# Kernel optimization log

Hardware: AMD Instinct MI355X
Metric: run time of the kernel (lower is better)

The kernel has to match this reference:

```python
import jax, jax.numpy as jnp
from jax import lax

D_MODEL = 1024
BATCH = 2
SEQ = 8192
DEPTH = 4
DEC_BATCH = 32
DEC_SEQ = 16
PAST_LEN = 1024

CHUNK = 64
Q_BLOCK = 128
N_MIXERS = 3
N_LAYERS_A = (DEPTH + 2) // 3
N_LAYERS_B = (DEPTH + 1) // 3
N_LAYERS_C = DEPTH // 3
EPS = 1e-6
MLA_HEADS = 16
MLA_Q_LORA = 512
MLA_KV_LORA = 256
MLA_NOPE = 64
MLA_ROPE = 32
MLA_V = 64
ROPE_BASE = 10000.0
MLA_SCALE = (MLA_NOPE + MLA_ROPE) ** -0.5
CMLP_CHUNK = 128
CMLP_WIDTH = 2048
CMLP_GROUPS = 8
DSA_HEADS = 16
DSA_HEAD_DIM = 64
DSA_SCALE = DSA_HEAD_DIM ** -0.5
IDX_HEADS = 8
IDX_DIM = 64
IDX_SCALE = IDX_DIM ** -0.5
TOPK_MAX = 256
D_FF = -(-8 * D_MODEL // (3 * 256)) * 256


def rmsnorm(x, g):
    xf = x.astype(jnp.float32)
    y = xf * lax.rsqrt(jnp.mean(xf * xf, axis=-1, keepdims=True) + EPS)
    return (y * g.astype(jnp.float32)).astype(x.dtype)


def layernorm(x, g, b):
    xf = x.astype(jnp.float32)
    mu = jnp.mean(xf, axis=-1, keepdims=True)
    xc = xf - mu
    y = xc * lax.rsqrt(jnp.mean(xc * xc, axis=-1, keepdims=True) + EPS)
    return (y * g.astype(jnp.float32) + b.astype(jnp.float32)).astype(x.dtype)


def rope(x, pos):
    half = x.shape[-1] // 2
    inv = ROPE_BASE ** (-jnp.arange(half, dtype=jnp.float32) / half)
    ang = pos.astype(jnp.float32)[:, None] * inv[None, :]
    ang = ang.reshape(ang.shape[:1] + (1,) * (x.ndim - 3) + (half,))
    cos, sin = jnp.cos(ang), jnp.sin(ang)
    x1, x2 = x[..., :half].astype(jnp.float32), x[..., half:].astype(jnp.float32)
    return jnp.concatenate([x1 * cos - x2 * sin, x1 * sin + x2 * cos], axis=-1).astype(x.dtype)


def chunk_mask(q_pos, k_pos):
    return (k_pos[None, :] // CHUNK) <= (q_pos[:, None] // CHUNK)


def to_blocks(a):
    b, s = a.shape[:2]
    return jnp.moveaxis(a.reshape((b, s // Q_BLOCK, Q_BLOCK) + a.shape[2:]), 1, 0)


def from_blocks(a):
    a = jnp.moveaxis(a, 0, 1)
    return a.reshape((a.shape[0], a.shape[1] * a.shape[2]) + a.shape[3:])


def swiglu(h, w_in, w_out):
    gu = h @ w_in
    return (jax.nn.silu(gu[..., :D_FF]) * gu[..., D_FF:]) @ w_out


def mla_project(h, pos, w_dq, g_q, w_uq, w_dkv, g_kv, w_ukv):
    c_q = rmsnorm(h @ w_dq, g_q)
    q = jnp.einsum('bsc,chd->bshd', c_q, w_uq)
    q_rope = rope(q[..., MLA_NOPE:], pos)
    q_lat = jnp.einsum('bshn,chn->bshc', q[..., :MLA_NOPE], w_ukv[..., :MLA_NOPE])
    kv = h @ w_dkv
    c_kv = rmsnorm(kv[..., :MLA_KV_LORA], g_kv)
    k_rope = rope(kv[..., MLA_KV_LORA:], pos)
    return q_lat, q_rope, c_kv, k_rope


def mla_attend(q_lat, q_rope, c_kv, k_rope, mask):
    s = (jnp.einsum('bqhc,bkc->bhqk', q_lat, c_kv)
         + jnp.einsum('bqhr,bkr->bhqk', q_rope, k_rope)).astype(jnp.float32) * MLA_SCALE
    p = jax.nn.softmax(jnp.where(mask, s, -jnp.inf), axis=-1).astype(c_kv.dtype)
    return jnp.einsum('bhqk,bkc->bqhc', p, c_kv)


def mla_output(out_lat, w_ukv, w_o):
    v = jnp.einsum('bqhc,chv->bqhv', out_lat, w_ukv[..., MLA_NOPE:])
    return v.reshape(v.shape[:2] + (MLA_HEADS * MLA_V,)) @ w_o


def mla_prompt(h, pos, w_dq, g_q, w_uq, w_dkv, g_kv, w_ukv, w_o):
    q_lat, q_rope, c_kv, k_rope = mla_project(h, pos, w_dq, g_q, w_uq, w_dkv, g_kv, w_ukv)
    nb = h.shape[1] // Q_BLOCK

    def blk(args):
        ql, qr, b0 = args
        q_pos = b0 * Q_BLOCK + jnp.arange(Q_BLOCK)
        return mla_attend(ql, qr, c_kv, k_rope, chunk_mask(q_pos, pos))

    out_lat = from_blocks(lax.map(blk, (to_blocks(q_lat), to_blocks(q_rope), jnp.arange(nb))))
    return mla_output(out_lat, w_ukv, w_o), c_kv, k_rope


def mla_sample(h, pos, c_cache, kr_cache, w_dq, g_q, w_uq, w_dkv, g_kv, w_ukv, w_o):
    q_lat, q_rope, c_new, kr_new = mla_project(h, pos, w_dq, g_q, w_uq, w_dkv, g_kv, w_ukv)
    c_all = jnp.concatenate([c_cache, c_new], axis=1)
    kr_all = jnp.concatenate([kr_cache, kr_new], axis=1)
    mask = jnp.ones((h.shape[1], c_all.shape[1]), dtype=bool)
    out_lat = mla_attend(q_lat, q_rope, c_all, kr_all, mask)
    return mla_output(out_lat, w_ukv, w_o), c_new, kr_new


def chunk_mlp_mix(h, w_in, ln_g, ln_b, w_s, b_s, w_out):
    b, s, _ = h.shape
    n = min(s, CMLP_CHUNK)
    uv = jax.nn.gelu(h @ w_in, approximate=False)
    u = uv[..., :CMLP_WIDTH]
    v = layernorm(uv[..., CMLP_WIDTH:], ln_g, ln_b)
    vg = v.reshape(b, s // n, n, CMLP_GROUPS, CMLP_WIDTH // CMLP_GROUPS)
    w = jnp.tril(w_s[:, :n, :n])
    mixed = jnp.einsum('gts,bcsgd->bctgd', w, vg) + b_s[:, :n].T[:, :, None]
    return (u * mixed.reshape(b, s, CMLP_WIDTH)) @ w_out, v


def dsa_project(h, w_qkv, w_qidx, w_kidx, g_kidx, w_widx):
    b, s, _ = h.shape
    qkv = (h @ w_qkv).reshape(b, s, 3, DSA_HEADS, DSA_HEAD_DIM)
    q_idx = (h @ w_qidx).reshape(b, s, IDX_HEADS, IDX_DIM)
    k_idx = rmsnorm(h @ w_kidx, g_kidx)
    w_idx = (h @ w_widx) * (IDX_HEADS ** -0.5)
    return qkv[:, :, 0], qkv[:, :, 1], qkv[:, :, 2], q_idx, k_idx, w_idx


def dsa_attend(q, q_idx, w_idx, k, v, k_idx, mask, topk):
    logits = jnp.einsum('bqhd,bld->bqhl', q_idx, k_idx).astype(jnp.float32) * IDX_SCALE
    score = jnp.einsum('bqh,bqhl->bql', w_idx.astype(jnp.float32), jax.nn.relu(logits))
    score = jnp.where(mask, score, -jnp.inf)
    sel_score, idx = lax.top_k(score, topk)
    valid = jnp.isfinite(sel_score)
    gather = jax.vmap(lambda kb, ib: kb[ib])
    k_sel, v_sel = gather(k, idx), gather(v, idx)
    s = jnp.einsum('bqhd,bqkhd->bhqk', q, k_sel).astype(jnp.float32) * DSA_SCALE
    p = jax.nn.softmax(jnp.where(valid[:, None], s, -jnp.inf), axis=-1).astype(v.dtype)
    return jnp.einsum('bhqk,bqkhd->bqhd', p, v_sel)


def dsa_output(out, w_o):
    return out.reshape(out.shape[:2] + (DSA_HEADS * DSA_HEAD_DIM,)) @ w_o


def dsa_prompt(h, pos, w_qkv, w_o, w_qidx, w_kidx, g_kidx, w_widx):
    q, k, v, q_idx, k_idx, w_idx = dsa_project(h, w_qkv, w_qidx, w_kidx, g_kidx, w_widx)
    seq = h.shape[1]
    topk = min(TOPK_MAX, seq // 4)

    def blk(args):
        qb, qib, wib, b0 = args
        q_pos = b0 * Q_BLOCK + jnp.arange(Q_BLOCK)
        return dsa_attend(qb, qib, wib, k, v, k_idx, chunk_mask(q_pos, pos), topk)

    out = from_blocks(lax.map(blk, (to_blocks(q), to_blocks(q_idx), to_blocks(w_idx),
                                    jnp.arange(seq // Q_BLOCK))))
    return dsa_output(out, w_o), k, v, k_idx


def dsa_sample(h, k_cache, v_cache, kidx_cache, w_qkv, w_o, w_qidx, w_kidx, g_kidx, w_widx):
    q, k_new, v_new, q_idx, kidx_new, w_idx = dsa_project(h, w_qkv, w_qidx, w_kidx, g_kidx, w_widx)
    k_all = jnp.concatenate([k_cache, k_new], axis=1)
    v_all = jnp.concatenate([v_cache, v_new], axis=1)
    kidx_all = jnp.concatenate([kidx_cache, kidx_new], axis=1)
    n_keys = k_all.shape[1]
    mask = jnp.ones((h.shape[1], n_keys), dtype=bool)
    out = dsa_attend(q, q_idx, w_idx, k_all, v_all, kidx_all, mask, min(TOPK_MAX, n_keys // 4))
    return dsa_output(out, w_o), k_new, v_new, kidx_new


def setup_inputs(seed: int = 0) -> dict:
    key = jax.random.key(seed)
    ks = iter(jax.random.split(key, 64))

    def nrm(shape, scale=1.0):
        return jax.random.normal(next(ks), shape, jnp.float32) * scale

    def gain(shape):
        return 1.0 + 0.05 * nrm(shape)

    NA, NB, NC, D = N_LAYERS_A, N_LAYERS_B, N_LAYERS_C, D_MODEL
    return {
        'x_prompt': nrm((BATCH, SEQ, D)),
        'x_sample': nrm((DEC_BATCH, DEC_SEQ, D)),
        'cache_mla_ckv': nrm((NA, DEC_BATCH, PAST_LEN, MLA_KV_LORA)),
        'cache_mla_krope': nrm((NA, DEC_BATCH, PAST_LEN, MLA_ROPE)),
        'cache_dsa_k': nrm((NC, DEC_BATCH, PAST_LEN, DSA_HEADS, DSA_HEAD_DIM)),
        'cache_dsa_v': nrm((NC, DEC_BATCH, PAST_LEN, DSA_HEADS, DSA_HEAD_DIM)),
        'cache_dsa_kidx': nrm((NC, DEC_BATCH, PAST_LEN, IDX_DIM)),
        'norm_mix': gain((DEPTH, D)),
        'norm_ffn': gain((DEPTH, D)),
        'norm_final': gain((D,)),
        'mla_w_dq': nrm((NA, D, MLA_Q_LORA), D ** -0.5),
        'mla_g_q': gain((NA, MLA_Q_LORA)),
        'mla_w_uq': nrm((NA, MLA_Q_LORA, MLA_HEADS, MLA_NOPE + MLA_ROPE), MLA_Q_LORA ** -0.5),
        'mla_w_dkv': nrm((NA, D, MLA_KV_LORA + MLA_ROPE), D ** -0.5),
        'mla_g_kv': gain((NA, MLA_KV_LORA)),
        'mla_w_ukv': nrm((NA, MLA_KV_LORA, MLA_HEADS, MLA_NOPE + MLA_V), MLA_KV_LORA ** -0.5),
        'mla_w_o': nrm((NA, MLA_HEADS * MLA_V, D), (MLA_HEADS * MLA_V) ** -0.5),
        'cmlp_w_in': nrm((NB, D, 2 * CMLP_WIDTH), D ** -0.5),
        'cmlp_ln_g': gain((NB, CMLP_WIDTH)),
        'cmlp_ln_b': nrm((NB, CMLP_WIDTH), 0.02),
        'cmlp_w_s': nrm((NB, CMLP_GROUPS, CMLP_CHUNK, CMLP_CHUNK), CMLP_CHUNK ** -0.5),
        'cmlp_b_s': gain((NB, CMLP_GROUPS, CMLP_CHUNK)),
        'cmlp_w_out': nrm((NB, CMLP_WIDTH, D), CMLP_WIDTH ** -0.5),
        'dsa_w_qkv': nrm((NC, D, 3 * DSA_HEADS * DSA_HEAD_DIM), D ** -0.5),
        'dsa_w_o': nrm((NC, DSA_HEADS * DSA_HEAD_DIM, D), (DSA_HEADS * DSA_HEAD_DIM) ** -0.5),
        'dsa_w_qidx': nrm((NC, D, IDX_HEADS * IDX_DIM), D ** -0.5),
        'dsa_w_kidx': nrm((NC, D, IDX_DIM), D ** -0.5),
        'dsa_g_kidx': gain((NC, IDX_DIM)),
        'dsa_w_widx': nrm((NC, D, IDX_HEADS), D ** -0.5),
        'ffn_w_in': nrm((DEPTH, D, 2 * D_FF), D ** -0.5),
        'ffn_w_out': nrm((DEPTH, D_FF, D), D_FF ** -0.5),
    }


def reference(x_prompt, x_sample, cache_mla_ckv, cache_mla_krope, cache_dsa_k, cache_dsa_v, cache_dsa_kidx,
              norm_mix, norm_ffn, norm_final,
# ... rest of the reference not shown
```

## Files before the change

### kernel.hip

```cpp
#include <hip/hip_runtime.h>
#include <hip/hip_cooperative_groups.h>
#include <cstdio>
#include <cstring>
#include <cmath>
namespace cg = cooperative_groups;

typedef unsigned short bf16_t;
using bf16x8 = __attribute__((ext_vector_type(8))) short;
using f32x16 = __attribute__((ext_vector_type(16))) float;
using f32x2v = __attribute__((ext_vector_type(2))) float;
using bf2v = __attribute__((ext_vector_type(2))) __bf16;
#define DI __device__ __forceinline__
#define MFMA32(a, b, c) __builtin_amdgcn_mfma_f32_32x32x16_bf16((a), (b), (c), 0, 0, 0)

constexpr int TP = 16384, TS = 512, T = TP + TS;
constexpr int NT = 512;
constexpr int SPAD = 1088, NKS = 1040;
constexpr int KROWS = TP + 32 * SPAD;
constexpr int DFF = 2816;
constexpr float LOG2E = 1.4426950408889634f;
constexpr float EPS = 1e-6f;

constexpr size_t OFF_X = 0;
constexpr size_t OFF_H = OFF_X + (size_t)T * 1024 * 4;
// ... 406 lines not shown
    {
      float4 g = *(const float4*)(gkv + lane * 4);
      float4 o = make_float4(c0.x * r2 * g.x, c0.y * r2 * g.y, c0.z * r2 * g.z, c0.w * r2 * g.w);
      float* op = (row < TP) ? p.out + O_CKVP + ((size_t)j * TP + row) * 256 : p.out + O_CKVS + ((size_t)j * TS + (row - TP)) * 256;
      *(float4*)(op + lane * 4) = o;
      uint2 pk; pk.x = pack2(o.x, o.y); pk.y = pack2(o.z, o.w);
      *(uint2*)(CKV + (size_t)rm * 256 + lane * 4) = pk;
    }
    if (lane < 16) {
      float x1 = rr[768 + lane], x2 = rr[784 + lane];
      int pos = tokpos(row);
      float2 cs = *(const float2*)(rope + ((size_t)pos * 16 + lane) * 2);
      float o1 = x1 * cs.x - x2 * cs.y, o2 = x1 * cs.y + x2 * cs.x;
      float* op = (row < TP) ? p.out + O_KRP + ((size_t)j * TP + row) * 32 : p.out + O_KRS + ((size_t)j * TS + (row - TP)) * 32;
      op[lane] = o1; op[16 + lane] = o2;
      KR[(size_t)rm * 32 + lane] = tobf(o1); KR[(size_t)rm * 32 + 16 + lane] = tobf(o2);
    }
  }
}

DI void dsa_rowops(PREF p, int bid, int nblk, int wv) {
  const int lane = ltid(wv) & 63, w = ltid(wv) >> 6;
  unsigned char* R = p.ws + OFF_R;
  const float* KIR = (const float*)(R + D_KIR);
  bf16_t* KI = (bf16_t*)(R + D_KI);
  const float* g = p.in[27];
  for (int row = bid * 8 + w; row < T; row += nblk * 8) {
    float v = KIR[(size_t)row * 64 + lane];
    float ss = wave_sum(v * v, lane);
    float r = rsqrtf(ss * (1.f / 64.f) + EPS);
    float o = v * r * g[lane];
    if (row < TP) p.out[O_DIP + (size_t)row * 64 + lane] = o; else p.out[O_DIS + (size_t)(row - TP) * 64 + lane] = o;
    KI[(size_t)rowmap(row) * 64 + lane] = tobf(o);
  }
}

DI void cmlp_ln_rows(PREF p, int bid, int nblk, int wv) {
  const int lane = ltid(wv) & 63, w = ltid(wv) >> 6;
  unsigned char* R = p.ws + OFF_R;
  const bf16_t* VR = (const bf16_t*)(R + C_VR);
  bf16_t* VLN = (bf16_t*)(R + C_VLN);
  const float* g = p.in[18]; const float* bb = p.in[19];
  for (int row = bid * 8 + w; row < T; row += nblk * 8) {
    float x[32];
    float sum = 0.f;
#pragma unroll
    for (int c = 0; c < 4; ++c) {
      uint4 u = *(const uint4*)(VR + (size_t)row * 2048 + c * 512 + lane * 8);
      x[c * 8 + 0] = bflo(u.x); x[c * 8 + 1] = bfhi(u.x); x[c * 8 + 2] = bflo(u.y); x[c * 8 + 3] = bfhi(u.y);
      x[c * 8 + 4] = bflo(u.z); x[c * 8 + 5] = bfhi(u.z); x[c * 8 + 6] = bflo(u.w); x[c * 8 + 7] = bfhi(u.w);
    }
#pragma unroll
    for (int i = 0; i < 32; ++i) sum += x[i];
    sum = wave_sum(sum, lane);
    float mu = sum * (1.f / 2048.f);
    float vs = 0.f;
#pragma unroll
    for (int i = 0; i < 32; ++i) { x[i] -= mu; vs += x[i] * x[i]; }
    vs = wave_sum(vs, lane);
    float r = rsqrtf(vs * (1.f / 2048.f) + EPS);
#pragma unroll
    for (int c = 0; c < 4; ++c) {
      int col = c * 512 + lane * 8;
      float y[8];
#pragma unroll
      for (int q = 0; q < 2; ++q) {
        float4 gg = *(const float4*)(g + col + q * 4), b4 = *(const float4*)(bb + col + q * 4);
        y[q * 4 + 0] = x[c * 8 + q * 4 + 0] * r * gg.x + b4.x; y[q * 4 + 1] = x[c * 8 + q * 4 + 1] * r * gg.y + b4.y;
        y[q * 4 + 2] = x[c * 8 + q * 4 + 2] * r * gg.z + b4.z; y[q * 4 + 3] = x[c * 8 + q * 4 + 3] * r * gg.w + b4.w;
      }
      uint4 pk; pk.x = pack2(y[0], y[1]); pk.y = pack2(y[2], y[3]); pk.z = pack2(y[4], y[5]); pk.w = pack2(y[6], y[7]);
      *(uint4*)(VLN + (size_t)row * 2048 + col) = pk;
      if (row >= TP) {
        float* o = p.out + O_CVS + (size_t)(row - TP) * 2048 + col;
        *(float4*)o = make_float4(y[0], y[1], y[2], y[3]); *(float4*)(o + 4) = make_float4(y[4], y[5], y[6], y[7]);
      }
    }
  }
}

DI void cmlp_mix_phase(PREF p, unsigned char* smem, int bid, int nblk, int wv) {
  const int tid = ltid(wv), lane = tid & 63, w = tid >> 6, wm = w >> 2, wn = w & 3, lr = lane & 31, lh = lane >> 5;
  unsigned char* R = p.ws + OFF_R;
  const bf16_t* U = (const bf16_t*)(R + C_U);
  const bf16_t* VLN = (const bf16_t*)(R + C_VLN);
  bf16_t* G = (bf16_t*)(R + C_G);
  const bf16_t* WT = (const bf16_t*)(p.ws + OFF_W) + W_TRIL;
  const float* bs = p.in[21];
  bf16_t* As = (bf16_t*)smem;
  bf16_t* Bs = As + 128 * 136;
  for (int u = bid; u < 1024; u += nblk) {
    const int g = u & 7, ch = u >> 3;
    const int col0 = g * 256;
#pragma unroll 2
    for (int i = 0; i < 4; ++i) {
      int v = tid + i * NT; int r = v >> 4, c = (v & 15) * 8;
      *(uint4*)(As + r * 136 + c) = *(const uint4*)(WT + ((size_t)g * 128 + r) * 128 + c);
    }
#pragma unroll 2
    for (int i = 0; i < 8; ++i) {
      int v = tid + i * NT; int s = v >> 5, c = (v & 31) * 8;
      uint4 x = *(const uint4*)(VLN + ((size_t)ch * 128 + s) * 2048 + col0 + c);
      Bs[(c + 0) * 136 + s] = (bf16_t)(x.x & 0xffff); Bs[(c + 1) * 136 + s] = (bf16_t)(x.x >> 16);
      Bs[(c + 2) * 136 + s] = (bf16_t)(x.y & 0xffff); Bs[(c + 3) * 136 + s] = (bf16_t)(x.y >> 16);
      Bs[(c + 4) * 136 + s] = (bf16_t)(x.z & 0xffff); Bs[(c + 5) * 136 + s] = (bf16_t)(x.z >> 16);
      Bs[(c + 6) * 136 + s] = (bf16_t)(x.w & 0xffff); Bs[(c + 7) * 136 + s] = (bf16_t)(x.w >> 16);
    }
    __syncthreads();
    f32x16 acc[2][2];
#pragma unroll
    for (int a = 0; a < 2; ++a)
#pragma unroll
      for (int b = 0; b < 2; ++b)
#pragma unroll
        for (int i = 0; i < 16; ++i) acc[a][b][i] = 0.f;
    const bf16_t* Asb = As + (wm * 64 + lr) * 136 + lh * 8;
    const bf16_t* Bsb = Bs + (wn * 64 + lr) * 136 + lh * 8;
    const int ns = (wm + 1) * 4;
    for (int s = 0; s < ns; ++s) {
      bf16x8 a0 = *(const bf16x8*)(Asb + s * 16);
      bf16x8 a1 = *(const bf16x8*)(Asb + 32 * 136 + s * 16);
      bf16x8 b0 = *(const bf16x8*)(Bsb + s * 16);
      bf16x8 b1 = *(const bf16x8*)(Bsb + 32 * 136 + s * 16);
      acc[0][0] = MFMA32(a0, b0, acc[0][0]);
      acc[0][1] = MFMA32(a0, b1, acc[0][1]);
      acc[1][0] = MFMA32(a1, b0, acc[1][0]);
      acc[1][1] = MFMA32(a1, b1, acc[1][1]);
    }
#pragma unroll
    for (int mi = 0; mi < 2; ++mi)
#pragma unroll
      for (int ni = 0; ni < 2; ++ni)
#pragma unroll
        for (int i = 0; i < 16; ++i) {
          int t = wm * 64 + mi * 32 + crow(i, lh);
          int col = col0 + wn * 64 + ni * 32 + lr;
          size_t off = ((size_t)ch * 128 + t) * 2048 + col;
          float mixed = acc[mi][ni][i] + bs[g * 128 + t];
          G[off] = tobf(frombf(U[off]) * mixed);
        }
    __syncthreads();
  }
  const float* wsf = p.in[20];
  for (int e = bid * NT + tid; e < TS * 2048; e += nblk * NT) {
    int row = e >> 11, col = e & 2047, b = row >> 4, t = row & 15, g = col >> 8;
    float a = bs[g * 128 + t];
    for (int s = 0; s <= t; ++s) a += wsf[((size_t)g * 128 + t) * 128 + s] * frombf(VLN[((size_t)TP + b * 16 + s) * 2048 + col]);
    size_t off = ((size_t)TP + row) * 2048 + col;
    G[off] = tobf(frombf(U[off]) * a);
  }
}

template <int DQK, bool IS_MLA, bool MASKED>
DI void attn_unit(const bf16_t* __restrict__ Qp, int ldq, int nq,
                  const bf16_t* __restrict__ Kp, int ldk, const bf16_t* __restrict__ KRp,
                  const bf16_t* __restrict__ Vtp, int ldv,
                  int nkt, int nkt_w, int nkeys, const unsigned* __restrict__ BMp,
                  bf16_t* __restrict__ AOp, unsigned char* smem_half, int wv) {
  constexpr int KS = DQK + 8;
  constexpr int VS = 68;
  constexpr int NQS = DQK / 16;
  const int tid = ltid(wv) & 255, lane = tid & 63, w = tid >> 6, lr = lane & 31, lh = lane >> 5;
  bf16_t* Ks = (bf16_t*)smem_half;
  bf16_t* Vs = Ks + 2 * 64 * KS;
  const bool q_ok = (w * 32 + lr) < nq;
  const int qrow = q_ok ? (w * 32 + lr) : 0;
  bf16x8 qf[NQS];
#pragma unroll
  for (int s = 0; s < NQS; ++s) qf[s] = *(const bf16x8*)(Qp + (size_t)qrow * ldq + s * 16 + lh * 8);
  f32x16 oacc[2];
#pragma unroll
  for (int d = 0; d < 2; ++d)
#pragma unroll
    for (int i = 0; i < 16; ++i) oacc[d][i] = 0.f;
  float m_run = -INFINITY, l_run = 0.f;
  const int kkey = tid >> 3, kc = (tid & 7) * 8;
  const int rkey = tid >> 2, rc = (tid & 3) * 8;
  const int vd = tid >> 3, vk = (tid & 7) * 8;
  uint4 rk[2], rr, rv[2];
  rr = make_uint4(0, 0, 0, 0);
  uint2 bm_next = make_uint2(0xffffffffu, 0xffffffffu), bm_cur = bm_next;
  auto gload = [&](int kt) {
    const int key0 = kt * 64;
#pragma unroll
    for (int i = 0; i < 2; ++i) rk[i] = *(const uint4*)(Kp + (size_t)(key0 + kkey + 32 * i) * ldk + kc);
    if constexpr (IS_MLA) rr = *(const uint4*)(KRp + (size_t)(key0 + rkey) * 32 + rc);
#pragma unroll
    for (int i = 0; i < 2; ++i) rv[i] = *(const uint4*)(Vtp + (size_t)(vd + 32 * i) * ldv + key0 + vk);
    if constexpr (MASKED) { if (BMp) bm_next = *(const uint2*)(BMp + (size_t)qrow * 256 + kt * 2); }
  };
  auto sstore = [&](int buf) {
    bf16_t* Kb = Ks + buf * 64 * KS; bf16_t* Vb = Vs + buf * 64 * VS;
#pragma unroll
    for (int i = 0; i < 2; ++i) *(uint4*)(Kb + (kkey + 32 * i) * KS + kc) = rk[i];
    if constexpr (IS_MLA) *(uint4*)(Kb + rkey * KS + 64 + rc) = rr;
#pragma unroll
    for (int i = 0; i < 2; ++i) {
      uint2 lo = make_uint2(rv[i].x, rv[i].y), hi = make_uint2(rv[i].z, rv[i].w);
      *(uint2*)(Vb + (vd + 32 * i) * VS + vk) = lo;
      *(uint2*)(Vb + (vd + 32 * i) * VS + vk + 4) = hi;
    }
  };
  __syncthreads();
  gload(0); sstore(0); bm_cur = bm_next;
  __syncthreads();
  for (int kt = 0; kt < nkt; ++kt) {
    const int buf = kt & 1;
    if (kt + 1 < nkt) gload(kt + 1);
    if (kt < nkt_w) {
      const bf16_t* Kb = Ks + buf * 64 * KS; const bf16_t* Vb = Vs + buf * 64 * VS;
      const uint2 bmw = bm_cur;
      f32x16 sacc[2];
#pragma unroll
      for (int mt = 0; mt < 2; ++mt) {
#pragma unroll
        for (int i = 0; i < 16; ++i) sacc[mt][i] = 0.f;
#pragma unroll
        for (int s = 0; s < NQS; ++s) {
          bf16x8 kf = *(const bf16x8*)(Kb + (mt * 32 + lr) * KS + s * 16 + lh * 8);
          sacc[mt] = MFMA32(kf, qf[s], sacc[mt]);
        }
      }
      float mx = -INFINITY;
#pragma unroll
      for (int mt = 0; mt < 2; ++mt) {
        const unsigned wbits = mt ? bmw.y : bmw.x;
#pragma unroll
        for (int i = 0; i < 16; ++i) {
          if constexpr (MASKED) {
            const int kin = crow(i, lh);
            const int key = kt * 64 + mt * 32 + kin;
            bool ok = (key < nkeys) && ((wbits >> kin) & 1u);
            sacc[mt][i] = ok ? sacc[mt][i] : -INFINITY;
          }
          mx = fmaxf(mx, sacc[mt][i]);
        }
      }
      mx = fmaxf(mx, shflx(mx, 32, lane));
      const float m_new = fmaxf(m_run, mx);
      const float m_safe = (m_new == -INFINITY) ? 0.f : m_new;
      const float alpha = __builtin_amdgcn_exp2f(m_run - m_safe);
      const bool changed = m_new > m_run;
      m_run = m_new;
      float ls = 0.f;
#pragma unroll
      for (int mt = 0; mt < 2; ++mt)
#pragma unroll
        for (int i = 0; i < 16; ++i) { float pv = __builtin_amdgcn_exp2f(sacc[mt][i] - m_safe); sacc[mt][i] = pv; ls += pv; }
      l_run = l_run * alpha + ls;
      if (__builtin_amdgcn_ballot_w64(changed) != 0ull) {
#pragma unroll
        for (int d = 0; d < 2; ++d)
#pragma unroll
          for (int i = 0; i < 16; ++i) oacc[d][i] *= alpha;
      }
#pragma unroll
      for (int mt = 0; mt < 2; ++mt)
#pragma unroll
        for (int s = 0; s < 2; ++s) {
          uint4 pp;
          pp.x = pack2(sacc[mt][8 * s + 0], sacc[mt][8 * s + 1]);
          pp.y = pack2(sacc[mt][8 * s + 2], sacc[mt][8 * s + 3]);
          pp.z = pack2(sacc[mt][8 * s + 4], sacc[mt][8 * s + 5]);
          pp.w = pack2(sacc[mt][8 * s + 6], sacc[mt][8 * s + 7]);
          bf16x8 pf = __builtin_bit_cast(bf16x8, pp);
#pragma unroll
          for (int dt = 0; dt < 2; ++dt) {
            const bf16_t* vrow = Vb + (dt * 32 + lr) * VS + mt * 32 + 16 * s + 4 * lh;
            uint2 lo = *(const uint2*)(vrow), hi = *(const uint2*)(vrow + 8);
            uint4 vv = make_uint4(lo.x, lo.y, hi.x, hi.y);
            bf16x8 vf = __builtin_bit_cast(bf16x8, vv);
            oacc[dt] = MFMA32(vf, pf, oacc[dt]);
          }
        }
    }
    if (kt + 1 < nkt) { sstore(buf ^ 1); bm_cur = bm_next; }
    __syncthreads();
  }
  if (nkt_w > 0) {
    float lt = l_run + shflx(l_run, 32, lane);
    float inv = lt > 0.f ? 1.f / lt : 0.f;
    if (q_ok) {
      bf16_t* orow = AOp + (size_t)(w * 32 + lr) * 1024;
#pragma unroll
      for (int dt = 0; dt < 2; ++dt)
#pragma unroll
        for (int g = 0; g < 4; ++g) {
          uint2 pk;
          pk.x = pack2(oacc[dt][4 * g] * inv, oacc[dt][4 * g + 1] * inv);
          pk.y = pack2(oacc[dt][4 * g + 2] * inv, oacc[dt][4 * g + 3] * inv);
          *(uint2*)(orow + dt * 32 + 8 * g + 4 * lh) = pk;
        }
    }
  }
}


DI int snake_idx(int i, int bid, int nblk) { return i * nblk + ((i & 1) ? (nblk - 1 - bid) : bid); }

template <bool IS_MLA>
DI void attn_phase(PREF p, unsigned char* smem, int bid, int nblk, int wv) {
  unsigned char* R = p.ws + OFF_R;
  const int tl = ltid(wv);
  const int hf = tl >> 8, w = (tl >> 6) & 3;
  unsigned char* smh = smem + hf * 45056;
  const int total = 1024 + 256;
  for (int i = 0; i * nblk < total; ++i) {
    int pu = snake_idx(i, bid, nblk);
    if (pu >= total) continue;
    if constexpr (IS_MLA) {
      const bf16_t* Q = (const bf16_t*)(R + R_Q); const bf16_t* KN = (const bf16_t*)(R + R_KN);
      const bf16_t* KR = (const bf16_t*)(R + R_KR); const bf16_t* VT = (const bf16_t*)(R + R_VT);
      bf16_t* AO = (bf16_t*)(R + R_RAW);
      if (pu < 1024) {
        int qt = 63 - (pu >> 4), bh = (pu & 15) * 2 + hf, b = bh >> 4, h = bh & 15;
        int q0 = b * 8192 + qt * 128;
        attn_unit<96, true, false>(Q + (size_t)q0 * 1536 + h * 96, 1536, 128,
                            KN + (size_t)(b * 8192) * 1024 + h * 64, 1024, KR + (size_t)(b * 8192) * 32,
                            VT + (size_t)((b * 16 + h) * 64) * 8192, 8192,
                            2 * qt + 2, 2 * qt + 1 + (w >> 1), 1 << 30, nullptr,
                            AO + (size_t)q0 * 1024 + h * 64, smh, wv);
      } else {
        int u = (pu - 1024) * 2 + hf, b = u >> 4, h = u & 15;
        int q0 = TP + b * 16;
        attn_unit<96, true, true>(Q + (size_t)q0 * 1536 + h * 96, 1536, 16,
                            KN + (size_t)(TP + b * SPAD) * 1024 + h * 64, 1024, KR + (size_t)(TP + b * SPAD) * 32,
                            VT + (size_t)TP * 1024 + (size_t)((b * 16 + h) * 64) * SPAD, SPAD,
                            17, (w == 0) ? 17 : 0, NKS, nullptr,
                            AO + (size_t)q0 * 1024 + h * 64, smh, wv);
      }
    } else {
      const bf16_t* Q = (const bf16_t*)(R + D_Q); const bf16_t* KK = (const bf16_t*)(R + D_K);
      const bf16_t* VT = (const bf16_t*)(R + D_VT); const unsigned* BM = (const unsigned*)(R + D_BM);
      bf16_t* AO = (bf16_t*)(R + D_AO);
      if (pu < 1024) {
        int qt = 63 - (pu >> 4), bh = (pu & 15) * 2 + hf, b = bh >> 4, h = bh & 15;
        int q0 = b * 8192 + qt * 128;
        attn_unit<64, false, true>(Q + (size_t)q0 * 1024 + h * 64, 1024, 128,
                             KK + (size_t)(b * 8192) * 1024 + h * 64, 1024, nullptr,
                             VT + (size_t)((b * 16 + h) * 64) * 8192, 8192,
                             2 * qt + 2, 2 * qt + 1 + (w >> 1), 1 << 30, BM + (size_t)q0 * 256,
                             AO + (size_t)q0 * 1024 + h * 64, smh, wv);
      } else {
        int u = (pu - 1024) * 2 + hf, b = u >> 4, h = u & 15;
        int q0 = TP + b * 16;
        attn_unit<64, false, true>(Q + (size_t)q0 * 1024 + h * 64, 1024, 16,
                             KK + (size_t)(TP + b * SPAD) * 1024 + h * 64, 1024, nullptr,
                             VT + (size_t)TP * 1024 + (size_t)((b * 16 + h) * 64) * SPAD, SPAD,
                             17, (w == 0) ? 17 : 0, NKS, BM + (size_t)q0 * 256,
                             AO + (size_t)q0 * 1024 + h * 64, smh, wv);
      }
    }
  }
}

constexpr int CAP = 128;
DI int score_bin(float s) {
  unsigned u = __float_as_uint(s);
  int e = (int)((u & 0x7fffffffu) >> 19);
  int m = min(max(e, 1840), 2095) - 1840;
  return (u >> 31) ? (255 - m) : (256 + m);
}

DI void idx_unit(const bf16_t* __restrict__ QI, const float* __restrict__ WI, int q_row0, int nq,
                 const bf16_t* __restrict__ KI, int L, unsigned* __restrict__ BM, unsigned char* smem, int wv) {
  const int tid = ltid(wv), lane = tid & 63, w = tid >> 6, lr = lane & 31, lh = lane >> 5;
  bf16_t* Qs = (bf16_t*)smem;
  float* Ws = (float*)(smem + 36864);
  unsigned* hist = (unsigned*)(smem + 36864 + 1024);
  float* cand_s = (float*)hist;
  int* cand_i = (int*)(smem + 36864 + 1024 + 16384);
  int* bstar = (int*)(smem + 36864 + 1024 + 32768);
  int* need = bstar + 32;
  int* ncand = need + 32;
  __syncthreads();
#pragma unroll
  for (int i = 0; i < 4; ++i) {
    int v = tid + i * NT;
    int hd = v >> 8, q = (v >> 3) & 31, c = (v & 7) * 8;
    int qq = q < nq ? q : 0;
    *(uint4*)(Qs + (hd * 32 + q) * 72 + c) = *(const uint4*)(QI + (size_t)(q_row0 + qq) * 512 + hd * 64 + c);
  }
  if (tid < 256) { int hd = tid >> 5, q = tid & 31; int qq = q < nq ? q : 0; Ws[hd * 32 + q] = WI[(size_t)(q_row0 + qq) * 8 + hd]; }
  for (int i = tid; i < 32 * 256; i += NT) hist[i] = 0u;
  if (tid < 32) { bstar[tid] = -1; need[tid] = 0; ncand[tid] = 0; }
  __syncthreads();
  const int ntile = (L + 255) >> 8;
  const bool do_select = L > 256;
  for (int pass = do_select ? 0 : 1; pass < 2; ++pass) {
    for (int kt = 0; kt < ntile; ++kt) {
      const int key0 = kt * 256 + w * 32;
      if (key0 < L) {
        const int key = key0 + lr;
        bf16x8 kf[4];
#pragma unroll
        for (int s = 0; s < 4; ++s) kf[s] = *(const bf16x8*)(KI + (size_t)key * 64 + s * 16 + lh * 8);
        float sc[16];
#pragma unroll
        for (int i = 0; i < 16; ++i) sc[i] = 0.f;
#pragma unroll 1
        for (int hd = 0; hd < 8; ++hd) {
          f32x16 acc;
#pragma unroll
          for (int i = 0; i < 16; ++i) acc[i] = 0.f;
#pragma unroll
          for (int s = 0; s < 4; ++s) {
            bf16x8 qf = *(const bf16x8*)(Qs + (hd * 32 + lr) * 72 + s * 16 + lh * 8);
            acc = MFMA32(qf, kf[s], acc);
          }
#pragma unroll
          for (int g = 0; g < 4; ++g) {
            float4 wv = *(const float4*)(Ws + hd * 32 + 8 * g + 4 * lh);
            sc[4 * g + 0] += wv.x * fmaxf(acc[4 * g + 0], 0.f);
            sc[4 * g + 1] += wv.y * fmaxf(acc[4 * g + 1], 0.f);
            sc[4 * g + 2] += wv.z * fmaxf(acc[4 * g + 2], 0.f);
            sc[4 * g + 3] += wv.w * fmaxf(acc[4 * g + 3], 0.f);
          }
        }
        const bool kvalid = key < L;
        if (pass == 0) {
#pragma unroll
          for (int i = 0; i < 16; ++i) {
            int q = crow(i, lh);
            if (kvalid) { int b = score_bin(sc[i]); atomicAdd(&hist[q * 256 + (b >> 1)], (b & 1) ? 65536u : 1u); }
          }
        } else {
#pragma unroll
          for (int i = 0; i < 16; ++i) {
            int q = crow(i, lh);
            int b = score_bin(sc[i]);
            int bs = bstar[q];
            bool sel = kvalid && (b > bs);
            bool cnd = kvalid && (b == bs);
            unsigned long long bal = __ballot(sel);
            if (lr == 0 && q < nq) BM[(size_t)(q_row0 + q) * 256 + (key0 >> 5)] = (unsigned)(bal >> (32 * lh));
            if (cnd) {
              int pos = atomicAdd(&ncand[q], 1);
              if (pos < CAP) { cand_s[q * CAP + pos] = sc[i]; cand_i[q * CAP + pos] = key; }
            }
          }
        }
      }
    }
    __syncthreads();
    if (pass == 0) {
      for (int qi = 0; qi < 4; ++qi) {
        const int q = w * 4 + qi;
        unsigned hw[4];
#pragma unroll
        for (int k = 0; k < 4; ++k) hw[k] = hist[q * 256 + 255 - 4 * lane - k];
        int cnt = 0;
#pragma unroll
        for (int k = 0; k < 4; ++k) cnt += (int)(hw[k] >> 16) + (int)(hw[k] & 0xffffu);
        int pre = cnt;
#pragma unroll
        for (int o = 1; o < 64; o <<= 1) { int t = __builtin_amdgcn_ds_bpermute(((lane - o) & 63) << 2, pre); if (lane >= o) pre += t; }
        unsigned long long bal = __ballot(pre >= 256);
        if (bal != 0ull) {
          int fl = __ffsll((long long)bal) - 1;
          if (lane == fl) {
            int running = pre - cnt;
            int bsel = -1, above = 0;
#pragma unroll
            for (int k = 0; k < 4; ++k) {
              int chi = (int)(hw[k] >> 16), clo = (int)(hw[k] & 0xffffu);
              if (bsel < 0) { if (running + chi >= 256) { bsel = 511 - 8 * lane - 2 * k; above = running; } else running += chi; }
              if (bsel < 0) { if (running + clo >= 256) { bsel = 510 - 8 * lane - 2 * k; above = running; } else running += clo; }
            }
            bstar[q] = bsel; need[q] = 256 - above;
          }
        }
      }
      __syncthreads();
    }
  }
  __threadfence();
  __syncthreads();
  if (do_select) {
    for (int pi = tid; pi < 32 * CAP; pi += NT) {
      int q = pi / CAP, c = pi - q * CAP;
      int n = min(ncand[q], CAP);
      if (c < n && q < nq) {
        float sv = cand_s[q * CAP + c]; int iv = cand_i[q * CAP + c];
        int rank = 0;
        for (int j = 0; j < n; ++j) {
          float sj = cand_s[q * CAP + j]; int ij = cand_i[q * CAP + j];
          rank += (sj > sv || (sj == sv && ij < iv)) ? 1 : 0;
        }
        if (rank < need[q]) atomicOr(&BM[(size_t)(q_row0 + q) * 256 + (iv >> 5)], 1u << (iv & 31));
      }
    }
  }
  __syncthreads();
}

DI void idx_phase(PREF p, unsigned char* smem, int bid, int nblk, int wv) {
  unsigned char* R = p.ws + OFF_R;
  const bf16_t* QI = (const bf16_t*)(R + D_QI); const float* WI = (const float*)(R + D_WI);
  const bf16_t* KI = (const bf16_t*)(R + D_KI); unsigned* BM = (unsigned*)(R + D_BM);
  const int total = 512 + 32;
  for (int i = 0; i * nblk < total; ++i) {
    int idx = snake_idx(i, bid, nblk);
    if (idx >= total) continue;
// ... 309 lines not shown
```

Before: 5.666 ms.

## Widen attention units to 256 queries and 128-key tiles per block

The attention phase previously split each 512-thread block into two independent 256-thread halves, each handling a 128-query tile with 64-key steps. Now all 8 waves of a block work on one 256-query tile per (batch, head) and step through keys 128 at a time, with key and value indices clamped at the sequence end. The goal is more reuse of each staged K/V tile in shared memory and half as many loop iterations and barriers. In exchange, the conditional skip of the output rescale is removed, there are fewer and larger work units (which may worsen load balance on the causal triangle), and each wave does more causal-masked work per tile.

```diff
diff --git a/kernel.hip b/kernel.hip
--- a/kernel.hip
+++ b/kernel.hip
@@ -582,17 +582,17 @@
 }
 
 template <int DQK, bool IS_MLA, bool MASKED>
-DI void attn_unit(const bf16_t* __restrict__ Qp, int ldq, int nq,
-                  const bf16_t* __restrict__ Kp, int ldk, const bf16_t* __restrict__ KRp,
-                  const bf16_t* __restrict__ Vtp, int ldv,
-                  int nkt, int nkt_w, int nkeys, const unsigned* __restrict__ BMp,
-                  bf16_t* __restrict__ AOp, unsigned char* smem_half, int wv) {
+DI void attn8_unit(const bf16_t* __restrict__ Qp, int ldq, int nq,
+                   const bf16_t* __restrict__ Kp, int ldk, const bf16_t* __restrict__ KRp,
+                   const bf16_t* __restrict__ Vtp, int ldv, int kmax,
+                   int nit, int nk64_w, int nkeys, const unsigned* __restrict__ BMp,
+                   bf16_t* __restrict__ AOp, unsigned char* smem, int wv) {
   constexpr int KS = DQK + 8;
-  constexpr int VS = 68;
+  constexpr int VS = 132;
   constexpr int NQS = DQK / 16;
-  const int tid = ltid(wv) & 255, lane = tid & 63, w = tid >> 6, lr = lane & 31, lh = lane >> 5;
-  bf16_t* Ks = (bf16_t*)smem_half;
-  bf16_t* Vs = Ks + 2 * 64 * KS;
+  const int tid = ltid(wv), lane = tid & 63, w = tid >> 6, lr = lane & 31, lh = lane >> 5;
+  bf16_t* Ks = (bf16_t*)smem;
+  bf16_t* Vs = Ks + 2 * 128 * KS;
   const bool q_ok = (w * 32 + lr) < nq;
   const int qrow = q_ok ? (w * 32 + lr) : 0;
   bf16x8 qf[NQS];
@@ -606,97 +606,90 @@
   float m_run = -INFINITY, l_run = 0.f;
   const int kkey = tid >> 3, kc = (tid & 7) * 8;
   const int rkey = tid >> 2, rc = (tid & 3) * 8;
-  const int vd = tid >> 3, vk = (tid & 7) * 8;
-  uint4 rk[2], rr, rv[2];
+  const int vd = tid >> 4, vk = (tid & 15) * 8;
+  uint4 rk0, rk1, rr, rv0, rv1;
   rr = make_uint4(0, 0, 0, 0);
-  uint2 bm_next = make_uint2(0xffffffffu, 0xffffffffu), bm_cur = bm_next;
-  auto gload = [&](int kt) {
-    const int key0 = kt * 64;
-#pragma unroll
-    for (int i = 0; i < 2; ++i) rk[i] = *(const uint4*)(Kp + (size_t)(key0 + kkey + 32 * i) * ldk + kc);
-    if constexpr (IS_MLA) rr = *(const uint4*)(KRp + (size_t)(key0 + rkey) * 32 + rc);
-#pragma unroll
-    for (int i = 0; i < 2; ++i) rv[i] = *(const uint4*)(Vtp + (size_t)(vd + 32 * i) * ldv + key0 + vk);
-    if constexpr (MASKED) { if (BMp) bm_next = *(const uint2*)(BMp + (size_t)qrow * 256 + kt * 2); }
-  };
-  auto sstore = [&](int buf) {
-    bf16_t* Kb = Ks + buf * 64 * KS; bf16_t* Vb = Vs + buf * 64 * VS;
-#pragma unroll
-    for (int i = 0; i < 2; ++i) *(uint4*)(Kb + (kkey + 32 * i) * KS + kc) = rk[i];
-    if constexpr (IS_MLA) *(uint4*)(Kb + rkey * KS + 64 + rc) = rr;
-#pragma unroll
-    for (int i = 0; i < 2; ++i) {
-      uint2 lo = make_uint2(rv[i].x, rv[i].y), hi = make_uint2(rv[i].z, rv[i].w);
-      *(uint2*)(Vb + (vd + 32 * i) * VS + vk) = lo;
-      *(uint2*)(Vb + (vd + 32 * i) * VS + vk + 4) = hi;
-    }
-  };
+  uint4 bm_next = make_uint4(0xffffffffu, 0xffffffffu, 0xffffffffu, 0xffffffffu), bm_cur = bm_next;
+#define GLOAD(it_) do { const int key0_ = (it_) * 128; \
+    { int kr_ = min(key0_ + kkey, kmax - 1); rk0 = *(const uint4*)(Kp + (size_t)kr_ * ldk + kc); } \
+    { int kr_ = min(key0_ + kkey + 64, kmax - 1); rk1 = *(const uint4*)(Kp + (size_t)kr_ * ldk + kc); } \
+    if constexpr (IS_MLA) { int kr_ = min(key0_ + rkey, kmax - 1); rr = *(const uint4*)(KRp + (size_t)kr_ * 32 + rc); } \
+    { int kv_ = min(key0_ + vk, kmax - 8); rv0 = *(const uint4*)(Vtp + (size_t)vd * ldv + kv_); rv1 = *(const uint4*)(Vtp + (size_t)(vd + 32) * ldv + kv_); } \
+    if constexpr (MASKED) { if (BMp) bm_next = *(const uint4*)(BMp + (size_t)qrow * 256 + (it_) * 4); } } while (0)
+#define SSTORE(buf_) do { bf16_t* Kb_ = Ks + (buf_) * 128 * KS; bf16_t* Vb_ = Vs + (buf_) * 64 * VS; \
+    *(uint4*)(Kb_ + kkey * KS + kc) = rk0; *(uint4*)(Kb_ + (kkey + 64) * KS + kc) = rk1; \
+    if constexpr (IS_MLA) *(uint4*)(Kb_ + rkey * KS + 64 + rc) = rr; \
+    *(uint2*)(Vb_ + vd * VS + vk) = make_uint2(rv0.x, rv0.y); *(uint2*)(Vb_ + vd * VS + vk + 4) = make_uint2(rv0.z, rv0.w); \
+    *(uint2*)(Vb_ + (vd + 32) * VS + vk) = make_uint2(rv1.x, rv1.y); *(uint2*)(Vb_ + (vd + 32) * VS + vk + 4) = make_uint2(rv1.z, rv1.w); } while (0)
+  const int nit_w = (nk64_w + 1) >> 1;
   __syncthreads();
-  gload(0); sstore(0); bm_cur = bm_next;
+  GLOAD(0); SSTORE(0); bm_cur = bm_next;
   __syncthreads();
-  for (int kt = 0; kt < nkt; ++kt) {
-    const int buf = kt & 1;
-    if (kt + 1 < nkt) gload(kt + 1);
-    if (kt < nkt_w) {
-      const bf16_t* Kb = Ks + buf * 64 * KS; const bf16_t* Vb = Vs + buf * 64 * VS;
-      const uint2 bmw = bm_cur;
-      f32x16 sacc[2];
-#pragma unroll
-      for (int mt = 0; mt < 2; ++mt) {
-#pragma unroll
-        for (int i = 0; i < 16; ++i) sacc[mt][i] = 0.f;
+  for (int it = 0; it < nit; ++it) {
+    const int buf = it & 1;
+    if (it + 1 < nit) GLOAD(it + 1);
+    if (it < nit_w) {
+      const bf16_t* Kb = Ks + buf * 128 * KS; const bf16_t* Vb = Vs + buf * 64 * VS;
+      f32x16 sacc[4];
+#pragma unroll
+      for (int t4 = 0; t4 < 4; ++t4) {
+#pragma unroll
+        for (int i = 0; i < 16; ++i) sacc[t4][i] = 0.f;
 #pragma unroll
         for (int s = 0; s < NQS; ++s) {
-          bf16x8 kf = *(const bf16x8*)(Kb + (mt * 32 + lr) * KS + s * 16 + lh * 8);
-          sacc[mt] = MFMA32(kf, qf[s], sacc[mt]);
+          bf16x8 kf = *(const bf16x8*)(Kb + (t4 * 32 + lr) * KS + s * 16 + lh * 8);
+          sacc[t4] = MFMA32(kf, qf[s], sacc[t4]);
         }
       }
+      if ((2 * it + 1) >= nk64_w) {
+#pragma unroll
+        for (int t4 = 2; t4 < 4; ++t4)
+#pragma unroll
+          for (int i = 0; i < 16; ++i) sacc[t4][i] = -INFINITY;
+      }
       float mx = -INFINITY;
 #pragma unroll
-      for (int mt = 0; mt < 2; ++mt) {
-        const unsigned wbits = mt ? bmw.y : bmw.x;
+      for (int t4 = 0; t4 < 4; ++t4) {
+        const unsigned wbits = (t4 == 0) ? bm_cur.x : (t4 == 1) ? bm_cur.y : (t4 == 2) ? bm_cur.z : bm_cur.w;
 #pragma unroll
         for (int i = 0; i < 16; ++i) {
           if constexpr (MASKED) {
             const int kin = crow(i, lh);
-            const int key = kt * 64 + mt * 32 + kin;
+            const int key = it * 128 + t4 * 32 + kin;
             bool ok = (key < nkeys) && ((wbits >> kin) & 1u);
-            sacc[mt][i] = ok ? sacc[mt][i] : -INFINITY;
+            sacc[t4][i] = ok ? sacc[t4][i] : -INFINITY;
           }
-          mx = fmaxf(mx, sacc[mt][i]);
+          mx = fmaxf(mx, sacc[t4][i]);
         }
       }
       mx = fmaxf(mx, shflx(mx, 32, lane));
       const float m_new = fmaxf(m_run, mx);
       const float m_safe = (m_new == -INFINITY) ? 0.f : m_new;
       const float alpha = __builtin_amdgcn_exp2f(m_run - m_safe);
-      const bool changed = m_new > m_run;
       m_run = m_new;
       float ls = 0.f;
 #pragma unroll
-      for (int mt = 0; mt < 2; ++mt)
-#pragma unroll
-        for (int i = 0; i < 16; ++i) { float pv = __builtin_amdgcn_exp2f(sacc[mt][i] - m_safe); sacc[mt][i] = pv; ls += pv; }
+      for (int t4 = 0; t4 < 4; ++t4)
+#pragma unroll
+        for (int i = 0; i < 16; ++i) { float pv = __builtin_amdgcn_exp2f(sacc[t4][i] - m_safe); sacc[t4][i] = pv; ls += pv; }
       l_run = l_run * alpha + ls;
-      if (__builtin_amdgcn_ballot_w64(changed) != 0ull) {
-#pragma unroll
-        for (int d = 0; d < 2; ++d)
-#pragma unroll
-          for (int i = 0; i < 16; ++i) oacc[d][i] *= alpha;
-      }
-#pragma unroll
-      for (int mt = 0; mt < 2; ++mt)
+#pragma unroll
+      for (int d = 0; d < 2; ++d)
+#pragma unroll
+        for (int i = 0; i < 16; ++i) oacc[d][i] *= alpha;
+#pragma unroll
+      for (int t4 = 0; t4 < 4; ++t4)
 #pragma unroll
         for (int s = 0; s < 2; ++s) {
           uint4 pp;
-          pp.x = pack2(sacc[mt][8 * s + 0], sacc[mt][8 * s + 1]);
-          pp.y = pack2(sacc[mt][8 * s + 2], sacc[mt][8 * s + 3]);
-          pp.z = pack2(sacc[mt][8 * s + 4], sacc[mt][8 * s + 5]);
-          pp.w = pack2(sacc[mt][8 * s + 6], sacc[mt][8 * s + 7]);
+          pp.x = pack2(sacc[t4][8 * s + 0], sacc[t4][8 * s + 1]);
+          pp.y = pack2(sacc[t4][8 * s + 2], sacc[t4][8 * s + 3]);
+          pp.z = pack2(sacc[t4][8 * s + 4], sacc[t4][8 * s + 5]);
+          pp.w = pack2(sacc[t4][8 * s + 6], sacc[t4][8 * s + 7]);
           bf16x8 pf = __builtin_bit_cast(bf16x8, pp);
 #pragma unroll
           for (int dt = 0; dt < 2; ++dt) {
-            const bf16_t* vrow = Vb + (dt * 32 + lr) * VS + mt * 32 + 16 * s + 4 * lh;
+            const bf16_t* vrow = Vb + (dt * 32 + lr) * VS + t4 * 32 + 16 * s + 4 * lh;
             uint2 lo = *(const uint2*)(vrow), hi = *(const uint2*)(vrow + 8);
             uint4 vv = make_uint4(lo.x, lo.y, hi.x, hi.y);
             bf16x8 vf = __builtin_bit_cast(bf16x8, vv);
@@ -704,10 +697,10 @@
           }
         }
     }
-    if (kt + 1 < nkt) { sstore(buf ^ 1); bm_cur = bm_next; }
+    if (it + 1 < nit) { SSTORE(buf ^ 1); bm_cur = bm_next; }
     __syncthreads();
   }
-  if (nkt_w > 0) {
+  if (nit_w > 0) {
     float lt = l_run + shflx(l_run, 32, lane);
     float inv = lt > 0.f ? 1.f / lt : 0.f;
     if (q_ok) {
@@ -724,61 +717,60 @@
     }
   }
 }
-
+#undef GLOAD
+#undef SSTORE
 
 DI int snake_idx(int i, int bid, int nblk) { return i * nblk + ((i & 1) ? (nblk - 1 - bid) : bid); }
 
 template <bool IS_MLA>
 DI void attn_phase(PREF p, unsigned char* smem, int bid, int nblk, int wv) {
   unsigned char* R = p.ws + OFF_R;
-  const int tl = ltid(wv);
-  const int hf = tl >> 8, w = (tl >> 6) & 3;
-  unsigned char* smh = smem + hf * 45056;
-  const int total = 1024 + 256;
+  const int w = ltid(wv) >> 6;
+  const int total = 1024 + 512;
   for (int i = 0; i * nblk < total; ++i) {
-    int pu = snake_idx(i, bid, nblk);
-    if (pu >= total) continue;
+    int u = snake_idx(i, bid, nblk);
+    if (u >= total) continue;
     if constexpr (IS_MLA) {
       const bf16_t* Q = (const bf16_t*)(R + R_Q); const bf16_t* KN = (const bf16_t*)(R + R_KN);
       const bf16_t* KR = (const bf16_t*)(R + R_KR); const bf16_t* VT = (const bf16_t*)(R + R_VT);
       bf16_t* AO = (bf16_t*)(R + R_RAW);
-      if (pu < 1024) {
-        int qt = 63 - (pu >> 4), bh = (pu & 15) * 2 + hf, b = bh >> 4, h = bh & 15;
-        int q0 = b * 8192 + qt * 128;
-        attn_unit<96, true, false>(Q + (size_t)q0 * 1536 + h * 96, 1536, 128,
-                            KN + (size_t)(b * 8192) * 1024 + h * 64, 1024, KR + (size_t)(b * 8192) * 32,
-                            VT + (size_t)((b * 16 + h) * 64) * 8192, 8192,
-                            2 * qt + 2, 2 * qt + 1 + (w >> 1), 1 << 30, nullptr,
-                            AO + (size_t)q0 * 1024 + h * 64, smh, wv);
+      if (u < 1024) {
+        int qt = 31 - (u >> 5), bh = u & 31, b = bh >> 4, h = bh & 15;
+        int q0 = b * 8192 + qt * 256;
+        attn8_unit<96, true, false>(Q + (size_t)q0 * 1536 + h * 96, 1536, 256,
+                                    KN + (size_t)(b * 8192) * 1024 + h * 64, 1024, KR + (size_t)(b * 8192) * 32,
+                                    VT + (size_t)((b * 16 + h) * 64) * 8192, 8192, 8192,
+                                    2 * qt + 2, 4 * qt + 1 + (w >> 1), 1 << 30, nullptr,
+                                    AO + (size_t)q0 * 1024 + h * 64, smem, wv);
       } else {
-        int u = (pu - 1024) * 2 + hf, b = u >> 4, h = u & 15;
+        int v = u - 1024, b = v >> 4, h = v & 15;
         int q0 = TP + b * 16;
-        attn_unit<96, true, true>(Q + (size_t)q0 * 1536 + h * 96, 1536, 16,
-                            KN + (size_t)(TP + b * SPAD) * 1024 + h * 64, 1024, KR + (size_t)(TP + b * SPAD) * 32,
-                            VT + (size_t)TP * 1024 + (size_t)((b * 16 + h) * 64) * SPAD, SPAD,
-                            17, (w == 0) ? 17 : 0, NKS, nullptr,
-                            AO + (size_t)q0 * 1024 + h * 64, smh, wv);
+        attn8_unit<96, true, true>(Q + (size_t)q0 * 1536 + h * 96, 1536, 16,
+                                   KN + (size_t)(TP + b * SPAD) * 1024 + h * 64, 1024, KR + (size_t)(TP + b * SPAD) * 32,
+                                   VT + (size_t)TP * 1024 + (size_t)((b * 16 + h) * 64) * SPAD, SPAD, SPAD,
+                                   9, (w == 0) ? 17 : 0, NKS, nullptr,
+                                   AO + (size_t)q0 * 1024 + h * 64, smem, wv);
       }
     } else {
       const bf16_t* Q = (const bf16_t*)(R + D_Q); const bf16_t* KK = (const bf16_t*)(R + D_K);
       const bf16_t* VT = (const bf16_t*)(R + D_VT); const unsigned* BM = (const unsigned*)(R + D_BM);
       bf16_t* AO = (bf16_t*)(R + D_AO);
-      if (pu < 1024) {
-        int qt = 63 - (pu >> 4), bh = (pu & 15) * 2 + hf, b = bh >> 4, h = bh & 15;
-        int q0 = b * 8192 + qt * 128;
-        attn_unit<64, false, true>(Q + (size_t)q0 * 1024 + h * 64, 1024, 128,
-                             KK + (size_t)(b * 8192) * 1024 + h * 64, 1024, nullptr,
-                             VT + (size_t)((b * 16 + h) * 64) * 8192, 8192,
-                             2 * qt + 2, 2 * qt + 1 + (w >> 1), 1 << 30, BM + (size_t)q0 * 256,
-                             AO + (size_t)q0 * 1024 + h * 64, smh, wv);
+      if (u < 1024) {
+        int qt = 31 - (u >> 5), bh = u & 31, b = bh >> 4, h = bh & 15;
+        int q0 = b * 8192 + qt * 256;
+        attn8_unit<64, false, true>(Q + (size_t)q0 * 1024 + h * 64, 1024, 256,
+                                    KK + (size_t)(b * 8192) * 1024 + h * 64, 1024, nullptr,
+                                    VT + (size_t)((b * 16 + h) * 64) * 8192, 8192, 8192,
+                                    2 * qt + 2, 4 * qt + 1 + (w >> 1), 1 << 30, BM + (size_t)q0 * 256,
+                                    AO + (size_t)q0 * 1024 + h * 64, smem, wv);
       } else {
-        int u = (pu - 1024) * 2 + hf, b = u >> 4, h = u & 15;
+        int v = u - 1024, b = v >> 4, h = v & 15;
         int q0 = TP + b * 16;
-        attn_unit<64, false, true>(Q + (size_t)q0 * 1024 + h * 64, 1024, 16,
-                             KK + (size_t)(TP + b * SPAD) * 1024 + h * 64, 1024, nullptr,
-                             VT + (size_t)TP * 1024 + (size_t)((b * 16 + h) * 64) * SPAD, SPAD,
-                             17, (w == 0) ? 17 : 0, NKS, BM + (size_t)q0 * 256,
-                             AO + (size_t)q0 * 1024 + h * 64, smh, wv);
+        attn8_unit<64, false, true>(Q + (size_t)q0 * 1024 + h * 64, 1024, 16,
+                                    KK + (size_t)(TP + b * SPAD) * 1024 + h * 64, 1024, nullptr,
+                                    VT + (size_t)TP * 1024 + (size_t)((b * 16 + h) * 64) * SPAD, SPAD, SPAD,
+                                    9, (w == 0) ? 17 : 0, NKS, BM + (size_t)q0 * 256,
+                                    AO + (size_t)q0 * 1024 + h * 64, smem, wv);
       }
     }
   }
```

Measured after the change: 5.191 ms. 8.4% less time.
